# Kernel tuning notes

Measured on AMD Instinct MI355X. Metric: run time of the kernel, lower is better.

The kernel has to match this reference:

```python
import math
import jax, jax.numpy as jnp
from jax import lax

D_MODEL = 1024
BATCH = 4
SEQ = 8192
DEPTH = 4

HEAD_DIM = 64
MIX_WIDTH = D_MODEL
SWA_HEADS = 4
SWA_KV_HEADS = 2
SWA_WINDOW = 128
SWA_BLOCK = 128
NSA_HEADS = 4
NSA_CMP_BLOCK = 32
NSA_CMP_STRIDE = 16
NSA_CMP_HIDDEN = 128
NSA_SEL_BLOCK = 64
NSA_TOP_N = 16
NSA_WINDOW = 512
NSA_Q_BLOCK = 128
NSA_KV_STREAMS = 6
NSA_BRANCHES = 3
SWA_WIDTH = SWA_HEADS * HEAD_DIM
SWA_KV_WIDTH = SWA_KV_HEADS * HEAD_DIM
NSA_WIDTH = NSA_HEADS * HEAD_DIM
SSM_WIDTH = MIX_WIDTH - SWA_WIDTH - NSA_WIDTH
SSM_GROUP_CH = 16
SSM_GROUPS = SSM_WIDTH // SSM_GROUP_CH
SSM_STATE = 64
DT_MIN = 1e-3
DT_MAX = 1e-1
NUM_BUCKETS = 32
BUCKET_EXACT = NUM_BUCKETS // 2
BUCKET_MAX_DIST = 1024
N_BIAS_HEADS = SWA_HEADS + NSA_HEADS
D_FF = 4 * D_MODEL
EPS = 1e-6
NEG_INF = -1e30
SEL_FORCE = 1e4
OFF_QA = 0
OFF_KA = OFF_QA + SWA_WIDTH
OFF_VA = OFF_KA + SWA_KV_WIDTH
OFF_U = OFF_VA + SWA_KV_WIDTH
OFF_QC = OFF_U + SSM_WIDTH
OFF_KVC = OFF_QC + NSA_WIDTH
OFF_GC = OFF_KVC + NSA_KV_STREAMS * HEAD_DIM
IN_WIDTH = OFF_GC + NSA_BRANCHES * NSA_HEADS


def rms_norm(x, g):
    xf = x.astype(jnp.float32)
    y = xf * lax.rsqrt(jnp.mean(xf * xf, axis=-1, keepdims=True) + EPS)
    return (y * g.astype(jnp.float32)).astype(x.dtype)


def rel_bucket(dist):
    n = jnp.maximum(dist, 0)
    nf = jnp.maximum(n, 1).astype(jnp.float32)
    large = BUCKET_EXACT + (jnp.log(nf / BUCKET_EXACT) / math.log(BUCKET_MAX_DIST / BUCKET_EXACT)
                            * (NUM_BUCKETS - BUCKET_EXACT)).astype(jnp.int32)
    return jnp.where(n < BUCKET_EXACT, n, jnp.minimum(large, NUM_BUCKETS - 1))


def masked_softmax(logits, valid):
    p = jax.nn.softmax(jnp.where(valid, logits, NEG_INF), axis=-1)
    return jnp.where(valid, p, 0.0)


def swa_sink_mixer(q, k, v, sinks, bias_tbl):
    Bsz, L, H, d = q.shape
    KV = k.shape[2]
    G = H // KV
    nb = L // SWA_BLOCK
    pad = ((0, 0), (SWA_BLOCK, 0), (0, 0), (0, 0))
    kp = jnp.pad(k, pad).reshape(Bsz, nb + 1, SWA_BLOCK, KV, d)
    vp = jnp.pad(v, pad).reshape(Bsz, nb + 1, SWA_BLOCK, KV, d)
    kb = jnp.concatenate([kp[:, :-1], kp[:, 1:]], axis=2)
    vb = jnp.concatenate([vp[:, :-1], vp[:, 1:]], axis=2)
    qb = q.reshape(Bsz, nb, SWA_BLOCK, KV, G, d)
    lg = jnp.einsum('bnqkgd,bnskd->bnkgqs', qb, kb, preferred_element_type=jnp.float32) * (d ** -0.5)
    i = jnp.arange(SWA_BLOCK)[:, None]
    j = jnp.arange(2 * SWA_BLOCK)[None, :]
    dist = i - j + SWA_BLOCK
    bias = bias_tbl.astype(jnp.float32)[rel_bucket(dist)]
    bias = bias.transpose(2, 0, 1).reshape(KV, G, SWA_BLOCK, 2 * SWA_BLOCK)
    s_pos = jnp.arange(nb)[:, None] * SWA_BLOCK - SWA_BLOCK + j
    valid = ((dist >= 0) & (dist < SWA_WINDOW))[None] & (s_pos >= 0)[:, None, :]
    valid = valid[None, :, None, None]
    lg = jnp.where(valid, lg + bias, NEG_INF)
    sink = sinks.astype(jnp.float32).reshape(KV, G, 1, 1)
    m = jnp.maximum(jnp.max(lg, axis=-1, keepdims=True), sink)
    p = jnp.exp(lg - m)
    denom = jnp.sum(p, axis=-1, keepdims=True) + jnp.exp(sink - m)
    o = jnp.einsum('bnkgqs,bnskd->bnqkgd', p / denom, vb.astype(jnp.float32))
    return o.reshape(Bsz, L, H * d).astype(q.dtype)


def _scan_combine(left, right):
    a_l, b_l = left
    a_r, b_r = right
    return a_r * a_l, a_r * b_l + b_r


def s5_mixer(u, a_re, a_im, log_dt, b_re, b_im, c_re, c_im, d_skip, glu_w, glu_b):
    Bsz, L, W = u.shape
    f32 = jnp.float32
    uf = u.astype(f32).reshape(Bsz, L, SSM_GROUPS, SSM_GROUP_CH)
    A = lax.complex(a_re.astype(f32), a_im.astype(f32))
    dt = jnp.exp(log_dt.astype(f32))[:, None]
    A_bar = jnp.exp(A * dt)
    Bm = lax.complex(b_re.astype(f32), b_im.astype(f32))
    B_bar = ((A_bar - 1.0) / A)[..., None] * Bm
    Bu = jnp.einsum('blgp,gnp->blgn', uf.astype(jnp.complex64), B_bar)
    a_seq = jnp.broadcast_to(A_bar, (1, L) + A_bar.shape)
    _, states = lax.associative_scan(_scan_combine, (a_seq, Bu), axis=1)
    Cm = lax.complex(c_re.astype(f32), c_im.astype(f32))
    y = jnp.einsum('blgn,gpn->blgp', states, Cm).real
    y = y + d_skip.astype(f32).reshape(SSM_GROUPS, SSM_GROUP_CH) * uf
    z = jax.nn.gelu(y.reshape(Bsz, L, W))
    ab = z @ glu_w.astype(f32) + glu_b.astype(f32)
    out = ab[..., :W] * jax.nn.sigmoid(ab[..., W:])
    return out.astype(u.dtype)


def nsa_compress(tok, pos, w1, w2):
    Bsz, L, d = tok.shape
    ch = tok.reshape(Bsz, L // NSA_CMP_STRIDE, NSA_CMP_STRIDE, d)
    blocks = jnp.concatenate([ch[:, :-1], ch[:, 1:]], axis=2)
    M = blocks.shape[1]
    blocks = (blocks + pos).reshape(Bsz, M, NSA_CMP_BLOCK * d)
    return jax.nn.gelu(blocks @ w1) @ w2


def nsa_mixer(q, kv, gates, cmp_pos, cmp_w1, cmp_w2, g_kc, g_ks, g_kw, bias_tbl):
    Bsz, L, HC, d = q.shape
    f32 = jnp.float32
    k_cmp = rms_norm(nsa_compress(kv[:, :, 0], cmp_pos[0], cmp_w1[0], cmp_w2[0]), g_kc)
    v_cmp = nsa_compress(kv[:, :, 1], cmp_pos[1], cmp_w1[1], cmp_w2[1]).astype(f32)
    NS = L // NSA_SEL_BLOCK
    n_top = min(NSA_TOP_N, NS)
    k_sel = rms_norm(kv[:, :, 2], g_ks).reshape(Bsz, NS, NSA_SEL_BLOCK, d)
    v_sel = kv[:, :, 3].reshape(Bsz, NS, NSA_SEL_BLOCK, d)
    wpad = ((0, 0), (NSA_WINDOW, 0), (0, 0))
    k_win = jnp.pad(rms_norm(kv[:, :, 4], g_kw), wpad)
    v_win = jnp.pad(kv[:, :, 5], wpad)
    M = k_cmp.shape[1]
    cmp_start = jnp.arange(M) * NSA_CMP_STRIDE
    cmp_end = cmp_start + NSA_CMP_BLOCK - 1
    sel_start = jnp.arange(NS) * NSA_SEL_BLOCK
    overlap = ((cmp_start[:, None] < sel_start[None, :] + NSA_SEL_BLOCK)
               & (cmp_start[:, None] + NSA_CMP_BLOCK > sel_start[None, :])).astype(f32)
    bias_c = bias_tbl.astype(f32)
    bidx = jnp.arange(Bsz)[:, None, None]
    scale = d ** -0.5
    QB = NSA_Q_BLOCK

    def block(bi):
        t = bi * QB + jnp.arange(QB)
        qb = lax.dynamic_slice_in_dim(q, bi * QB, QB, axis=1)
        gb = lax.dynamic_slice_in_dim(gates, bi * QB, QB, axis=1).astype(f32)
        dist_c = t[:, None] - cmp_end[None, :]
        lg_c = jnp.einsum('bqhd,bmd->bhqm', qb, k_cmp, preferred_element_type=f32) * scale
        lg_c = lg_c + bias_c[rel_bucket(dist_c)].transpose(2, 0, 1)
        p_cmp = masked_softmax(lg_c, dist_c >= 0)
        o_cmp = jnp.einsum('bhqm,bmd->bqhd', p_cmp, v_cmp)
        imp = jnp.einsum('bhqm,mj->bqj', p_cmp, overlap)
        cur = t // NSA_SEL_BLOCK
        blk = jnp.arange(NS)[None, :]
        forced = (blk == 0) | (blk == cur[:, None]) | (blk == cur[:, None] - 1)
        future = sel_start[None, :] > t[:, None]
        score = jnp.where(forced, SEL_FORCE, jnp.where(future, -SEL_FORCE, imp))
        _, idx = lax.top_k(score, n_top)
        ks = k_sel[bidx, idx]
        vs = v_sel[bidx, idx].astype(f32)
        s_pos = idx[..., None] * NSA_SEL_BLOCK + jnp.arange(NSA_SEL_BLOCK)
        dist_s = t[None, :, None, None] - s_pos
        lg_s = jnp.einsum('bqhd,bqnsd->bqhns', qb, ks, preferred_element_type=f32) * scale
        lg_s = lg_s + jnp.moveaxis(bias_c[rel_bucket(dist_s)], -1, 2)
        shp = lg_s.shape
        valid_s = (dist_s >= 0).reshape(Bsz, QB, 1, -1)
        p_s = masked_softmax(lg_s.reshape(shp[:3] + (-1,)), valid_s).reshape(shp)
        o_sel = jnp.einsum('bqhns,bqnsd->bqhd', p_s, vs)
        kw = lax.dynamic_slice_in_dim(k_win, bi * QB, QB + NSA_WINDOW, axis=1)
        vw = lax.dynamic_slice_in_dim(v_win, bi * QB, QB + NSA_WINDOW, axis=1).astype(f32)
        w_pos = bi * QB - NSA_WINDOW + jnp.arange(QB + NSA_WINDOW)
        dist_w = t[:, None] - w_pos[None, :]
        valid_w = (dist_w >= 0) & (dist_w < NSA_WINDOW) & (w_pos[None, :] >= 0)
        lg_w = jnp.einsum('bqhd,bsd->bhqs', qb, kw, preferred_element_type=f32) * scale
        lg_w = lg_w + bias_c[rel_bucket(dist_w)].transpose(2, 0, 1)
        p_w = masked_softmax(lg_w, valid_w)
        o_win = jnp.einsum('bhqs,bsd->bqhd', p_w, vw)
        o = gb[..., 0:1] * o_cmp + gb[..., 1:2] * o_sel + gb[..., 2:3] * o_win
        return o.reshape(Bsz, QB, HC * d).astype(q.dtype)

    out = lax.map(block, jnp.arange(L // QB))
    return out.transpose(1, 0, 2, 3).reshape(Bsz, L, HC * d)


def setup_inputs(seed: int = 0) -> dict:
    key = jax.random.key(seed)
    ks = jax.random.split(key, 32)
    f32 = jnp.float32

    def nrm(k, shape, scale):
        return jax.random.normal(k, shape, f32) * scale

    G, N, P = SSM_GROUPS, SSM_STATE, SSM_GROUP_CH
    return {
        'x': nrm(ks[0], (BATCH, SEQ, D_MODEL), 1.0),
        'norm1_g': 1.0 + nrm(ks[1], (DEPTH, D_MODEL), 0.02),
        'w_in': nrm(ks[2], (DEPTH, D_MODEL, IN_WIDTH), D_MODEL ** -0.5),
        'qk_g': 1.0 + nrm(ks[3], (DEPTH, 6, HEAD_DIM), 0.02),
        'sinks': nrm(ks[4], (DEPTH, SWA_HEADS), 0.5),
        'rel_bias': nrm(ks[5], (NUM_BUCKETS, N_BIAS_HEADS), 0.2),
        'ssm_a_re': -0.5 * jnp.exp(nrm(ks[6], (DEPTH, G, N), 0.05)),
        'ssm_a_im': math.pi * jnp.arange(N, dtype=f32)[None, None, :] + nrm(ks[7], (DEPTH, G, N), 0.01),
        'ssm_log_dt': jax.random.uniform(ks[8], (DEPTH, G), f32, math.log(DT_MIN), math.log(DT_MAX)),
        'ssm_b_re': nrm(ks[9], (DEPTH, G, N, P), (2 * P) ** -0.5),
        'ssm_b_im': nrm(ks[10], (DEPTH, G, N, P), (2 * P) ** -0.5),
        'ssm_c_re': nrm(ks[11], (DEPTH, G, P, N), N ** -0.5),
        'ssm_c_im': nrm(ks[12], (DEPTH, G, P, N), N ** -0.5),
# ... rest of the reference not shown
```

## Files before the change

### kernel.hip

```cpp
#include <hip/hip_runtime.h>
#include <hip/hip_cooperative_groups.h>
#include <cstdio>
namespace cg = cooperative_groups;

typedef _Float16 h16;
typedef __attribute__((ext_vector_type(8))) _Float16 h16x8;
typedef __attribute__((ext_vector_type(4))) float f32x4;

constexpr int NT = 512;
constexpr int NW = NT / 64;
constexpr int BATCH = 4, SEQ = 8192, NTOK = BATCH * SEQ, DM = 1024, DEPTH = 4, IW = 1676, IWP = 1792, DFF = 4096;
constexpr int OFF_U = 512, OFF_QC = 1024, OFF_KVC = 1280, OFF_GC = 1664;
constexpr int NCMP = 511;
constexpr float EPS = 1e-6f;

constexpr size_t SZ_WIN = (size_t)IWP * DM * 2, SZ_WGLU = (size_t)1024 * 512 * 2, SZ_WOUT = (size_t)DM * DM * 2,
                 SZ_WUP = (size_t)DFF * DM * 2, SZ_WDN = (size_t)DM * DFF * 2;
constexpr size_t O_WIN = 0;
constexpr size_t O_WGLU = O_WIN + DEPTH * SZ_WIN;
constexpr size_t O_WOUT = O_WGLU + DEPTH * SZ_WGLU;
constexpr size_t O_WUP = O_WOUT + DEPTH * SZ_WOUT;
constexpr size_t O_WDN = O_WUP + DEPTH * SZ_WUP;
constexpr size_t O_XB = O_WDN + DEPTH * SZ_WDN;
constexpr size_t O_SSQ = O_XB + (size_t)NTOK * DM * 2;
// ... 260 lines not shown
        const float2* bb = bbs + (size_t)(lg * 64 + n) * 16;
#pragma unroll
        for (int q = 0; q < 16; ++q) { float2 b = bb[q]; acc[q] += xr * b.x - xi * b.y; }
      }
    }
    h16x8 v0, v1;
#pragma unroll
    for (int q = 0; q < 8; ++q) { v0[q] = (h16)acc[q]; v1[q] = (h16)acc[8 + q]; }
    h16* kt = (h16*)(WS(p) + O_KTAB + (size_t)lg * SZ_KTAB) + slot * 256 + pp * 16;
    *(h16x8*)kt = v0;
    *(h16x8*)(kt + 8) = v1;
  }
  for (int i = gt; i < 128 * 64; i += ngt) {
    double2 ap = apow[((i >> 6) * 65 + 64) * 64 + (i & 63)];
    ((float2*)(WS(p) + O_AT))[i] = make_float2((float)ap.x, (float)ap.y);
  }
  for (int i = gt; i < DEPTH * 2 * 128; i += ngt) {
    const float* pp = (const float*)(WS(p) + O_B1P) + (size_t)(i >> 7) * 32 * 128 + (i & 127);
    float a = 0.f;
    for (int kc = 0; kc < 32; ++kc) a += pp[kc * 128];
    ((float*)(WS(p) + O_BIAS1))[i] = a;
  }
}

__device__ __forceinline__ void ssm_endstates(const Params& p, int l) {
  const int tid = opaque_tid(), lane = tid & 63, w = tid >> 6;
  const int gw = blockIdx.x * NW + w, nw = gridDim.x * NW;
  const h16* P = (const h16*)(WS(p) + O_P);
  float* E = (float*)(WS(p) + O_E);
  for (int unit = gw; unit < 32 * 32; unit += nw) {
    int g = unit >> 5, ctile = unit & 31;
    const h16* W1 = (const h16*)(WS(p) + O_W1 + (size_t)(l * 32 + g) * SZ_W13);
    int gch = ctile * 16 + (lane & 15);
    const h16* ub = P + (size_t)gch * 64 * IWP + OFF_U + g * 16 + ((lane >> 4) & 1) * 8 + (size_t)(lane >> 5) * IWP;
    f32x4 acc[8];
#pragma unroll
    for (int mt = 0; mt < 8; ++mt) acc[mt] = f32x4{0.f, 0.f, 0.f, 0.f};
#pragma unroll 2
    for (int ks = 0; ks < 32; ++ks) {
      h16x8 B = *(const h16x8*)(ub + (size_t)(ks * 2) * IWP);
#pragma unroll
      for (int mt = 0; mt < 8; ++mt) {
        h16x8 A = *(const h16x8*)(W1 + ((size_t)(ks * 4 + (lane >> 4)) * 128 + mt * 16 + (lane & 15)) * 8);
        acc[mt] = __builtin_amdgcn_mfma_f32_16x16x32_f16(A, B, acc[mt], 0, 0, 0);
      }
    }
#pragma unroll
    for (int mt = 0; mt < 8; ++mt)
      *(f32x4*)(E + ((size_t)gch * 32 + g) * 128 + mt * 16 + (lane >> 4) * 4) = acc[mt];
  }
}

constexpr int BU_PITCH = 1032, BS_PITCH = 136;
constexpr int SSMY_LDS = 65 * 512 + 16 * BU_PITCH * 2 + 16 * BS_PITCH * 2;
__device__ __forceinline__ void ssm_outputs(const Params& p, int l, char* lds) {
  const int tid = opaque_tid(), lane = tid & 63, w = tid >> 6;
  h16* Kt = (h16*)lds;
  h16* Bu = (h16*)(lds + 65 * 512);
  h16* Bs = (h16*)(lds + 65 * 512 + 16 * BU_PITCH * 2);
  const h16* P = (const h16*)(WS(p) + O_P);
  const float* E = (const float*)(WS(p) + O_E);
  h16* Z = (h16*)(WS(p) + O_Z);
  for (int unit = blockIdx.x; unit < 1024; unit += gridDim.x) {
    const int g = unit & 31, bc = unit >> 5, b = bc >> 3, ct = bc & 7;
    const int lg = l * 32 + g;
    __syncthreads();
    if (w == 0) {
      float2 at = ((const float2*)(WS(p) + O_AT))[lg * 64 + lane];
      const float2* Eb = (const float2*)E + ((size_t)(b * 128) * 32 + g) * 64 + lane;
      float sr = 0.f, si = 0.f;
      const int c0 = ct * 16;
#pragma unroll 8
      for (int c = 0; c < c0; ++c) {
        float2 e = Eb[(size_t)c * 2048];
        float nr = at.x * sr - at.y * si + e.x, ni = at.x * si + at.y * sr + e.y;
        sr = nr; si = ni;
      }
#pragma unroll
      for (int i = 0; i < 16; ++i) {
        Bs[i * BS_PITCH + 2 * lane] = (h16)sr;
        Bs[i * BS_PITCH + 2 * lane + 1] = (h16)si;
        float2 e = Eb[(size_t)(c0 + i) * 2048];
        float nr = at.x * sr - at.y * si + e.x, ni = at.x * si + at.y * sr + e.y;
        sr = nr; si = ni;
      }
    } else {
      const int t2 = tid - 64, n2 = NT - 64;
      const h16x8* ks = (const h16x8*)(WS(p) + O_KTAB + (size_t)lg * SZ_KTAB);
      for (int i = t2; i < 65 * 32; i += n2) ((h16x8*)Kt)[i] = ks[i];
      for (int i = t2; i < 2048; i += n2) {
        int tk = i >> 1, hf = i & 1;
        h16x8 v = *(const h16x8*)(P + ((size_t)b * SEQ + ct * 1024 + tk) * IWP + OFF_U + g * 16 + hf * 8);
        *(h16x8*)(Bu + (tk >> 6) * BU_PITCH + (tk & 63) * 16 + hf * 8) = v;
      }
    }
    __syncthreads();
    const float dt = expf(p.in[8][lg]);
    const int col = lane & 15, hi = lane >> 5, qh = (lane >> 4) & 1, p0 = (lane >> 4) * 4;
    const h16* W3 = (const h16*)(WS(p) + O_W3 + (size_t)lg * SZ_W13);
    float dsk[4];
    for (int j = 0; j < 4; ++j) dsk[j] = p.in[13][l * 512 + g * 16 + p0 + j];
    for (int r = 0; r < 64 / NW; ++r) {
      const int base = (r >> 1) * 2 * NW;
      const int tau = (r & 1) ? base + 2 * NW - 1 - w : base + w;
      f32x4 acc = {0.f, 0.f, 0.f, 0.f};
      const int nks = tau / 2 + 1;
      h16x8 A3[4];
#pragma unroll
      for (int ks = 0; ks < 4; ++ks)
        A3[ks] = *(const h16x8*)(W3 + ((size_t)((tau * 16 + ks * 4 + (lane >> 4)) * 16) + (lane & 15)) * 8);
      for (int i = 0; i < nks; ++i) {
        int j = tau - (2 * i + hi);
        h16x8 A = *(const h16x8*)(Kt + (j + 1) * 256 + (lane & 15) * 16 + qh * 8);
        h16x8 B = *(const h16x8*)(Bu + col * BU_PITCH + (2 * i + hi) * 16 + qh * 8);
        acc = __builtin_amdgcn_mfma_f32_16x16x32_f16(A, B, acc, 0, 0, 0);
      }
#pragma unroll
      for (int ks = 0; ks < 4; ++ks) {
        h16x8 B = *(const h16x8*)(Bs + col * BS_PITCH + ks * 32 + (lane >> 4) * 8);
        acc = __builtin_amdgcn_mfma_f32_16x16x32_f16(A3[ks], B, acc, 0, 0, 0);
      }
      const h16* up = Bu + col * BU_PITCH + tau * 16 + p0;
      size_t tok = ((size_t)b * 128 + ct * 16 + col) * 64 + tau;
      h16 zz[4];
      for (int j = 0; j < 4; ++j) zz[j] = (h16)gelu_tanh(dt * acc[j] + dsk[j] * (float)up[j]);
      typedef __attribute__((ext_vector_type(4))) _Float16 h16x4;
      h16x4 zv = {zz[0], zz[1], zz[2], zz[3]};
      *(h16x4*)(Z + tok * 512 + g * 16 + p0) = zv;
    }
  }
}

#define LAS __attribute__((address_space(3)))
typedef _Float16 h16x4 __attribute__((ext_vector_type(4)));
#define XB_TMO      128
#define XB_XCNT(j)  (256  + 64 * (j))
#define XB_XSUB(j)  (1280 + 64 * (j))
#define XB_XGEN(j)  (2304 + 64 * (j))
#define XB_TOP      3328
#define XB_TOPGEN   3392
#define XCD_BAR_WORDS 3456
#define XB_SPIN_CAP (1u << 18)

__device__ __forceinline__ unsigned xb_ld(unsigned* p)              { return __hip_atomic_load(p, __ATOMIC_RELAXED, __HIP_MEMORY_SCOPE_AGENT); }
__device__ __forceinline__ unsigned xb_add(unsigned* p, unsigned v) { return __hip_atomic_fetch_add(p, v, __ATOMIC_RELAXED, __HIP_MEMORY_SCOPE_AGENT); }
__device__ __forceinline__ unsigned xb_xcc_id() { return (unsigned)__builtin_amdgcn_s_getreg((3 << 11) | 20) & 0xFu; }
// ... 559 lines not shown
      }
#pragma unroll
      for (int nt = 0; nt < 8; ++nt)
#pragma unroll
        for (int j = 0; j < 4; ++j) red[(w * 16 + q4 * 4 + j) * 128 + nt * 16 + col] = acc[nt][j];
    }
    __syncthreads();
    {
      const int row = tid >> 5, c4 = (tid & 31) * 4;
      float4 sum = *(const float4*)(b1 + c4);
#pragma unroll
      for (int ww = 0; ww < 8; ++ww) {
        const float4 v = *(const float4*)(red + (ww * 16 + row) * 128 + c4);
        sum.x += v.x; sum.y += v.y; sum.z += v.z; sum.w += v.w;
      }
      *(h16x4*)(hid + row * 136 + c4) = pack4(gelu_tanh(sum.x), gelu_tanh(sum.y), gelu_tanh(sum.z), gelu_tanh(sum.w));
    }
    __syncthreads();
    f32x4 o2 = {0.f, 0.f, 0.f, 0.f};
    if (w < 4) {
#pragma unroll
      for (int ks = 0; ks < 4; ++ks) {
        const h16x8 A = *(const h16x8*)(hid + col * 136 + ks * 32 + q4 * 8);
        const h16x8 B = *(const h16x8*)(W2t + (size_t)(w * 16 + col) * 128 + ks * 32 + q4 * 8);
        o2 = __builtin_amdgcn_mfma_f32_16x16x32_f16(A, B, o2, 0, 0, 0);
      }
      if (st == 0) {
#pragma unroll
        for (int j = 0; j < 4; ++j) {
          float ss = sum16(o2[j] * o2[j]);
          if (col == 0) nrm2[w * 16 + q4 * 4 + j] = ss;
        }
      }
    }
    __syncthreads();
    if (w < 4) {
      const float g = p.in[3][(l * 6 + 3) * 64 + w * 16 + col];
      h16* dst = (h16*)(WS(p) + (st == 0 ? O_KCMP : O_VCMP));
#pragma unroll
      for (int j = 0; j < 4; ++j) {
        const int row = q4 * 4 + j, m = 16 * mt + row;
        float v = o2[j];
        if (st == 0) {
          float tot = nrm2[row] + nrm2[16 + row] + nrm2[32 + row] + nrm2[48 + row];
          v = v * rsqrtf(tot * (1.f / 64.f) + EPS) * g;
        }
        if (m >= NCMP) v = 0.f;
        dst[((size_t)b * 512 + m) * 64 + w * 16 + col] = (h16)v;
      }
    }
  }
}

template <int D, class LoadF, class StoreF, class CompF>
__device__ __forceinline__ void tile_pipeline(int n, LoadF load, StoreF store, CompF comp) {
  h16x8 rk[D], rv[D];
#pragma unroll
  for (int d = 0; d < D; ++d)
    if (d < n) load(d, rk[d], rv[d]);
  store(0, rk[0], rv[0]);
  if (D < n) load(D, rk[0], rv[0]);
  __syncthreads();
  for (int i0 = 0; i0 < n; i0 += D) {
#pragma unroll
    for (int d = 0; d < D; ++d) {
      const int i = i0 + d;
      if (i < n) {
        if (i + 1 < n) store(i + 1, rk[(d + 1) % D], rv[(d + 1) % D]);
        if (i + 1 + D < n) load(i + 1 + D, rk[(d + 1) % D], rv[(d + 1) % D]);
        comp(i);
        __syncthreads();
      }
    }
  }
}

constexpr int LDS_BIAS = 800 * 16;
__device__ __forceinline__ void phase_swa(const Params& p, int l, char* lds) {
  const int tid = opaque_tid(), lane = tid & 63, w = tid >> 6, col = lane & 15, q4 = lane >> 4;
  float* biasT = (float*)lds;
  h16* KV = (h16*)(lds + LDS_BIAS);
  float* nrm = (float*)(lds + LDS_BIAS + 4 * 64 * KP * 2);
  const h16* P = (const h16*)(WS(p) + O_P);
  const int* lut = (const int*)(WS(p) + O_LUT);
  h16* OAC = (h16*)(WS(p) + O_OAC);
  __syncthreads();
  for (int i = tid; i < 3200; i += NT) biasT[i] = p.in[5][lut[i % 800] * 8 + (i / 800)] * LOG2E;
  __syncthreads();
  const int head = w >> 1, kvh = w >> 2;
  const float sink = p.in[4][l * 4 + head] * LOG2E;
  const int srow = tid >> 3, c8 = tid & 7;
  float hpd[2][4], hpe[2][4];
  const bool nosel[2] = {false, false};
  for (int u = blockIdx.x; u < BATCH * 128; u += gridDim.x) {
    const int b = u >> 7, t0 = (u & 127) * 64;
    const h16* Pbat = P + (size_t)b * SEQ * IWP;
    h16x8 Q[2][2];
    int tq[2];
#pragma unroll
    for (int rg = 0; rg < 2; ++rg) {
      const int qb = (w & 1) * 32 + rg * 16;
      const h16* qp = Pbat + (size_t)(t0 + qb + col) * IWP + head * 64 + q4 * 8;
      Q[rg][0] = *(const h16x8*)qp;
      Q[rg][1] = *(const h16x8*)(qp + 32);
      tq[rg] = t0 + qb + col;
    }
// ... 13 lines not shown
        rk[h2] = ld_row8(Pbat + 256 + h2 * 64, IWP, sb + srow, SEQ, c8);
        rv[h2] = ld_row8(Pbat + 384 + h2 * 64, IWP, sb + srow, SEQ, c8);
      }
    }
    for (int i = i0; i < 3; ++i) {
      __syncthreads();
      for (int h2 = 0; h2 < 2; ++h2) {
        st_k(KV + h2 * 64 * KP, srow, c8, rk[h2]);
        st_k(KV + (2 + h2) * 64 * KP, srow, c8, rv[h2]);
      }
      __syncthreads();
      if (i + 1 < 3) {
        int sb = t0 - 128 + (i + 1) * 64;
        for (int h2 = 0; h2 < 2; ++h2) {
          rk[h2] = ld_row8(Pbat + 256 + h2 * 64, IWP, sb + srow, SEQ, c8);
          rv[h2] = ld_row8(Pbat + 384 + h2 * 64, IWP, sb + srow, SEQ, c8);
        }
      }
      const int kb = t0 - 128 + i * 64;
      attn_tile<M_SWA, 3>(Q, O, st, KV + kvh * 64 * KP, KV + (2 + kvh) * 64 * KP, biasT, tq, head, kb, false, nosel, hpd, hpe, lane);
    }
    __syncthreads();
#pragma unroll
    for (int rg = 0; rg < 2; ++rg) {
      const int qb = (w & 1) * 32 + rg * 16;
      const float lsum = sum4q(st[rg].l);
      const float mn = fmaxf(st[rg].m, sink);
      const float corr = __builtin_amdgcn_exp2f(st[rg].m - mn);
      const float inv = corr / (lsum * corr + __builtin_amdgcn_exp2f(sink - mn));
      float ss = 0.f;
#pragma unroll
      for (int nt = 0; nt < 4; ++nt) {
        O[rg][nt] *= inv;
#pragma unroll
        for (int j = 0; j < 4; ++j) ss += O[rg][nt][j] * O[rg][nt][j];
      }
      ss = sum4q(ss);
      if (q4 == 0) nrm[head * 64 + qb + col] = ss;
    }
    __syncthreads();
#pragma unroll
    for (int rg = 0; rg < 2; ++rg) {
      const int qi = (w & 1) * 32 + rg * 16 + col;
      const float tot = nrm[qi] + nrm[64 + qi] + nrm[128 + qi] + nrm[192 + qi];
      const float sc = rsqrtf(tot * (1.f / 256.f) + EPS);
#pragma unroll
      for (int nt = 0; nt < 4; ++nt)
        *(h16x4*)(OAC + ((size_t)b * SEQ + t0 + qi) * 1024 + head * 64 + nt * 16 + q4 * 4) =
            pack4(O[rg][nt][0] * sc, O[rg][nt][1] * sc, O[rg][nt][2] * sc, O[rg][nt][3] * sc);
    }
  }
}

constexpr int LDS_NSA = LDS_BIAS + 4 * 64 * KP * 2 + NW * 4 * 128 * 4 + 32 * 16;
constexpr int PFD = 4;
__device__ __forceinline__ void phase_nsa(const Params& p, int l, char* lds, const int parts = 15) {
  const int tid = opaque_tid(), lane = tid & 63, w = tid >> 6, col = lane & 15, q4 = lane >> 4;
  float* biasT = (float*)lds;
  h16* KV0 = (h16*)(lds + LDS_BIAS);
  float* impw = (float*)(lds + LDS_BIAS + 4 * 64 * KP * 2) + w * 4 * 128;
  unsigned long long* selm = (unsigned long long*)(lds + LDS_BIAS + 4 * 64 * KP * 2 + NW * 4 * 128 * 4);
#define KSB(i) (KV0 + ((i) & 1) * 2 * 64 * KP)
#define VTB(i) (KV0 + ((i) & 1) * 2 * 64 * KP + 64 * KP)
  const h16* P = (const h16*)(WS(p) + O_P);
  const int* lut = (const int*)(WS(p) + O_LUT);
  h16* OAC = (h16*)(WS(p) + O_OAC);
  __syncthreads();
  for (int i = tid; i < 3200; i += NT) biasT[i] = p.in[5][lut[i % 800] * 8 + 4 + (i / 800)] * LOG2E;
  __syncthreads();
  const int srow = tid >> 3, c8 = tid & 7;
  const int hd = col & 3, qw = col >> 2;
  float hpd[2][4], hpe[2][4];
  const bool nosel[2] = {false, false};
  for (int u = blockIdx.x; u < 1024; u += gridDim.x) {
    const int rnd = u >> 8, b = (u & 255) >> 6, ti = u & 63;
    const int tile = rnd == 0 ? 255 - ti : (rnd == 1 ? 128 + ti : (rnd == 2 ? 127 - ti : ti));
    const int t0 = tile * 32, cur = t0 >> 6;
    const h16* Pbat = P + (size_t)b * SEQ * IWP;
    const h16* KC = (const h16*)(WS(p) + O_KCMP) + (size_t)b * 512 * 64;
    const h16* VC = (const h16*)(WS(p) + O_VCMP) + (size_t)b * 512 * 64;
    h16x8 Q[2][2];
    int tq[2] = {0, 0};
    {
      const h16* qp = Pbat + (size_t)(t0 + w * 4 + qw) * IWP + OFF_QC + hd * 64 + q4 * 8;
      Q[0][0] = *(const h16x8*)qp;
      Q[0][1] = *(const h16x8*)(qp + 32);
      tq[0] = t0 + w * 4 + qw;
    }
    const h16* gp = Pbat + (size_t)tq[0] * IWP + OFF_GC + hd * 3;
    for (int i = lane; i < 512; i += 64) impw[i] = 0.f;
    f32x4 O[2][4], Oc[4];
    ColState st[2];
    int mvmax = t0 / 16 + 1;
    if (mvmax > NCMP) mvmax = NCMP;
    const int ntc = (mvmax + 63) >> 6;
    st[0].m = -1e30f; st[0].l = 0.f;
    if (parts & 1) tile_pipeline<PFD>(ntc,
      [&](int i, h16x8& k, h16x8& v) { k = ld_row8(KC, 64, i * 64 + srow, 512, c8); },
      [&](int i, const h16x8& k, const h16x8& v) { st_k(KSB(i), srow, c8, k); },
      [&](int i) {
        const bool far = t0 - 31 - 16 * (i * 64 + 63) >= 799;
        attn_tile<M_CMPA, 1>(Q, O, st, KSB(i), VTB(i), biasT, tq, hd, i * 64, far, nosel, hpd, hpe, lane);
      });
    {
      const float ls = sum4q(st[0].l);
      st[0].l = ls > 0.f ? 1.f / ls : 0.f;
    }
#pragma unroll
    for (int nt = 0; nt < 4; ++nt) O[0][nt] = f32x4{0.f, 0.f, 0.f, 0.f};
    float carry = 0.f;
    if (parts & 1) tile_pipeline<PFD>(ntc,
      [&](int i, h16x8& k, h16x8& v) { k = ld_row8(KC, 64, i * 64 + srow, 512, c8); v = ld_row8(VC, 64, i * 64 + srow, 512, c8); },
      [&](int i, const h16x8& k, const h16x8& v) { st_k(KSB(i), srow, c8, k); st_k(VTB(i), srow, c8, v); },
      [&](int i) {
        float hq[2][4], h3[2][4];
        const bool far = t0 - 31 - 16 * (i * 64 + 63) >= 799;
        attn_tile<M_CMPB, 1>(Q, O, st, KSB(i), VTB(i), biasT, tq, hd, i * 64, far, nosel, hq, h3, lane);
        float t3p = carry;
#pragma unroll
        for (int kt = 0; kt < 4; ++kt) {
          const float qs = quadsum(hq[0][kt]);
          const float t3 = quadsum(h3[0][kt]);
          const float up = __shfl(t3, (lane + 48) & 63);
          const float wrp = __shfl(t3p, (lane + 48) & 63);
          const float pk = (q4 == 0) ? wrp : up;
          if (hd == 0) impw[qw * 128 + i * 16 + kt * 4 + q4] = qs + pk;
          t3p = t3;
        }
        carry = t3p;
      });
    {
      const float g0 = (float)gp[0];
#pragma unroll
      for (int nt = 0; nt < 4; ++nt) Oc[nt] = O[0][nt] * g0;
    }
    if (parts & 2) {
      const int nforced = cur >= 2 ? 3 : cur + 1;
      const int npick = 16 - nforced;
      for (int qi = 0; qi < 4; ++qi) {
        const float* im = impw + qi * 128;
        const int j0 = lane, j1 = lane + 64;
        const float v0 = im[j0], v1 = im[j1];
        int r0 = 0, r1 = 0;
        for (int jp = 1; jp <= cur - 2; ++jp) {
          float vp = im[jp];
          r0 += (vp > v0 || (vp == v0 && jp < j0)) ? 1 : 0;
          r1 += (vp > v1 || (vp == v1 && jp < j1)) ? 1 : 0;
        }
        bool c0 = j0 >= 1 && j0 <= cur - 2, c1 = j1 <= cur - 2;
        bool f0 = j0 == 0 || j0 == cur || j0 == cur - 1, f1 = j1 == cur || j1 == cur - 1;
        unsigned long long mlo = __ballot(f0 || (c0 && r0 < npick));
        unsigned long long mhi = __ballot(f1 || (c1 && r1 < npick));
        if (lane == 0) { selm[(w * 4 + qi) * 2] = mlo; selm[(w * 4 + qi) * 2 + 1] = mhi; }
      }
    }
    asm volatile("" ::: "memory");
    const unsigned long long slo = selm[(w * 4 + qw) * 2], shi = selm[(w * 4 + qw) * 2 + 1];
#pragma unroll
    for (int nt = 0; nt < 4; ++nt) O[0][nt] = f32x4{0.f, 0.f, 0.f, 0.f};
    st[0].m = -1e30f; st[0].l = 0.f;
    if (parts & 4) tile_pipeline<PFD>(cur + 1,
      [&](int jb, h16x8& k, h16x8& v) {
        k = ld_row8(Pbat + OFF_KVC + 128, IWP, jb * 64 + srow, SEQ, c8);
        v = ld_row8(Pbat + OFF_KVC + 192, IWP, jb * 64 + srow, SEQ, c8); },
      [&](int jb, const h16x8& k, const h16x8& v) { st_k(KSB(jb), srow, c8, k); st_k(VTB(jb), srow, c8, v); },
      [&](int jb) {
        bool sb[2] = {false, false};
        sb[0] = ((jb < 64 ? (slo >> jb) : (shi >> (jb - 64))) & 1ull) != 0;
        const bool far = t0 - (jb * 64 + 63) >= 799;
        if (__any(sb[0])) attn_tile<M_SEL, 1>(Q, O, st, KSB(jb), VTB(jb), biasT, tq, hd, jb * 64, far, sb, hpd, hpe, lane);
      });
    {
      const float ls = sum4q(st[0].l);
      const float f = ls > 0.f ? (float)gp[1] / ls : 0.f;
#pragma unroll
      for (int nt = 0; nt < 4; ++nt) Oc[nt] += O[0][nt] * f;
    }
#pragma unroll
    for (int nt = 0; nt < 4; ++nt) O[0][nt] = f32x4{0.f, 0.f, 0.f, 0.f};
    st[0].m = -1e30f; st[0].l = 0.f;
    const int w0 = cur >= 8 ? cur - 8 : 0;
    if (parts & 8) tile_pipeline<PFD>(cur - w0 + 1,
      [&](int i, h16x8& k, h16x8& v) {
        k = ld_row8(Pbat + OFF_KVC + 256, IWP, (w0 + i) * 64 + srow, SEQ, c8);
        v = ld_row8(Pbat + OFF_KVC + 320, IWP, (w0 + i) * 64 + srow, SEQ, c8); },
      [&](int i, const h16x8& k, const h16x8& v) { st_k(KSB(i), srow, c8, k); st_k(VTB(i), srow, c8, v); },
      [&](int i) { attn_tile<M_WIN, 1>(Q, O, st, KSB(i), VTB(i), biasT, tq, hd, (w0 + i) * 64, false, nosel, hpd, hpe, lane); });
    {
      const float ls = sum4q(st[0].l);
      const float f = ls > 0.f ? (float)gp[2] / ls : 0.f;
      float ss = 0.f;
#pragma unroll
      for (int nt = 0; nt < 4; ++nt) {
        Oc[nt] += O[0][nt] * f;
#pragma unroll
        for (int j = 0; j < 4; ++j) ss += Oc[nt][j] * Oc[nt][j];
      }
      ss = quadsum(sum4q(ss));
      const float sc = rsqrtf(ss * (1.f / 256.f) + EPS);
#pragma unroll
      for (int nt = 0; nt < 4; ++nt)
        *(h16x4*)(OAC + ((size_t)b * SEQ + tq[0]) * 1024 + 256 + hd * 64 + nt * 16 + q4 * 4) =
            pack4(Oc[nt][0] * sc, Oc[nt][1] * sc, Oc[nt][2] * sc, Oc[nt][3] * sc);
    }
  }
#undef KSB
#undef VTB
}

constexpr int LDS_SWA = LDS_BIAS + 4 * 64 * KP * 2 + 1024;
constexpr int lds_max(int a, int b) { return a > b ? a : b; }
constexpr int LDS_BYTES = lds_max(lds_max(LDS_NSA, SSMY_LDS), lds_max(LDS_SWA, lds_max(LDS_GEMM, lds_max(LDS_CMP, 64 * 65 * 4))));

__global__ void __launch_bounds__(NT) fwd_megakernel(Params p) {
  cg::grid_group grid = cg::this_grid();
  __shared__ __attribute__((aligned(16))) char lds[LDS_BYTES];
  __shared__ uint4 xb_words;
  if (threadIdx.x == 0) xb_words = make_uint4(0u, 0u, 0u, 0u);
  __syncthreads();
  (void)xcd_barrier_post((unsigned*)(WS(p) + O_BAR), (volatile LAS unsigned*)&xb_words);
#define GBAR() do { XcdBarrier _b; _b.bar = (unsigned*)(WS(p) + O_BAR); _b.x = xb_xcc_id(); _b.st = (volatile LAS unsigned*)&xb_words; xcd_barrier(_b); } while (0)
  phase0(p, (float*)lds);
  grid.sync();
  phase0b(p);
  GBAR();
  for (int l = 0; l < DEPTH; ++l) {
    phase_gemm1(p, l, lds);
    GBAR();
    ssm_endstates(p, l);
    phase_compress(p, l, lds);
    GBAR();
    phase_nsa(p, l, lds);
    phase_swa(p, l, lds);
    ssm_outputs(p, l, lds);
    GBAR();
    phase_glu(p, l, lds);
    GBAR();
    phase_wout(p, l, lds);
    GBAR();
    phase_up(p, l, lds);
    GBAR();
    phase_down(p, l, lds);
    GBAR();
  }
}

extern "C" void kernel_launch(void* const* d_in, const int* in_sizes, int n_in, void* d_out, int out_size, void* d_ws,
                              size_t ws_size, hipStream_t stream) {
  static int grid_blocks = 0;
  if (!grid_blocks) {
    int dev = 0, cus = 0, per_cu = 0;
    (void)hipGetDevice(&dev);
    (void)hipDeviceGetAttribute(&cus, hipDeviceAttributeMultiprocessorCount, dev);
    (void)hipOccupancyMaxActiveBlocksPerMultiprocessor(&per_cu, fwd_megakernel, NT, 0);
    if (per_cu > 1) per_cu = 1;
// ... 16 lines not shown
```

Baseline: 7.885 ms.

## Process NSA key tiles in pairs and stage SSM chunk states in LDS

The NSA phase now loads and computes two 64-key tiles per pipeline step through a new attn_tile2 and pair_pipeline. This halves the number of barriers and online-softmax rescales per key, and the prefetch depth drops from 4 to 2 to hold the register budget. The SSM output phase now has all threads cooperatively stage the chunk-end state inputs E into LDS, so the serial wave-0 scan reads from LDS instead of strided global memory. The costs are a larger LDS footprint, which may lower occupancy, and more register pressure from the doubled score tiles.

```diff
diff --git a/kernel.hip b/kernel.hip
--- a/kernel.hip
+++ b/kernel.hip
@@ -336,12 +336,13 @@
 }
 
 constexpr int BU_PITCH = 1032, BS_PITCH = 136;
-constexpr int SSMY_LDS = 65 * 512 + 16 * BU_PITCH * 2 + 16 * BS_PITCH * 2;
+constexpr int SSMY_LDS = 65 * 512 + 16 * BU_PITCH * 2 + 16 * BS_PITCH * 2 + 128 * 64 * 8;
 __device__ __forceinline__ void ssm_outputs(const Params& p, int l, char* lds) {
   const int tid = opaque_tid(), lane = tid & 63, w = tid >> 6;
   h16* Kt = (h16*)lds;
   h16* Bu = (h16*)(lds + 65 * 512);
   h16* Bs = (h16*)(lds + 65 * 512 + 16 * BU_PITCH * 2);
+  float2* Es = (float2*)(lds + 65 * 512 + 16 * BU_PITCH * 2 + 16 * BS_PITCH * 2);
   const h16* P = (const h16*)(WS(p) + O_P);
   const float* E = (const float*)(WS(p) + O_E);
   h16* Z = (h16*)(WS(p) + O_Z);
@@ -349,14 +350,25 @@
     const int g = unit & 31, bc = unit >> 5, b = bc >> 3, ct = bc & 7;
     const int lg = l * 32 + g;
     __syncthreads();
+    const int c0 = ct * 16;
+    {
+      const h16x8* ks = (const h16x8*)(WS(p) + O_KTAB + (size_t)lg * SZ_KTAB);
+      for (int i = tid; i < 65 * 32; i += NT) ((h16x8*)Kt)[i] = ks[i];
+      for (int i = tid; i < 2048; i += NT) {
+        int tk = i >> 1, hf = i & 1;
+        h16x8 v = *(const h16x8*)(P + ((size_t)b * SEQ + ct * 1024 + tk) * IWP + OFF_U + g * 16 + hf * 8);
+        *(h16x8*)(Bu + (tk >> 6) * BU_PITCH + (tk & 63) * 16 + hf * 8) = v;
+      }
+      const float2* Eb = (const float2*)E + ((size_t)(b * 128) * 32 + g) * 64;
+      for (int i = tid; i < (c0 + 16) * 64; i += NT) Es[i] = Eb[(size_t)(i >> 6) * 2048 + (i & 63)];
+    }
+    __syncthreads();
     if (w == 0) {
       float2 at = ((const float2*)(WS(p) + O_AT))[lg * 64 + lane];
-      const float2* Eb = (const float2*)E + ((size_t)(b * 128) * 32 + g) * 64 + lane;
       float sr = 0.f, si = 0.f;
-      const int c0 = ct * 16;
 #pragma unroll 8
       for (int c = 0; c < c0; ++c) {
-        float2 e = Eb[(size_t)c * 2048];
+        float2 e = Es[c * 64 + lane];
         float nr = at.x * sr - at.y * si + e.x, ni = at.x * si + at.y * sr + e.y;
         sr = nr; si = ni;
       }
@@ -364,18 +376,9 @@
       for (int i = 0; i < 16; ++i) {
         Bs[i * BS_PITCH + 2 * lane] = (h16)sr;
         Bs[i * BS_PITCH + 2 * lane + 1] = (h16)si;
-        float2 e = Eb[(size_t)(c0 + i) * 2048];
+        float2 e = Es[(c0 + i) * 64 + lane];
         float nr = at.x * sr - at.y * si + e.x, ni = at.x * si + at.y * sr + e.y;
         sr = nr; si = ni;
-      }
-    } else {
-      const int t2 = tid - 64, n2 = NT - 64;
-      const h16x8* ks = (const h16x8*)(WS(p) + O_KTAB + (size_t)lg * SZ_KTAB);
-      for (int i = t2; i < 65 * 32; i += n2) ((h16x8*)Kt)[i] = ks[i];
-      for (int i = t2; i < 2048; i += n2) {
-        int tk = i >> 1, hf = i & 1;
-        h16x8 v = *(const h16x8*)(P + ((size_t)b * SEQ + ct * 1024 + tk) * IWP + OFF_U + g * 16 + hf * 8);
-        *(h16x8*)(Bu + (tk >> 6) * BU_PITCH + (tk & 63) * 16 + hf * 8) = v;
       }
     }
     __syncthreads();
@@ -1041,6 +1044,161 @@
   }
 }
 
+
+template <int MODE, int TM>
+__device__ __forceinline__ void attn_tile2(const h16x8 (&Q)[2], f32x4 (&O)[4], ColState& st, const h16* Ks0, const h16* Vt0,
+                                           const h16* Ks1, const h16* Vt1, const float* biasT, int tq, int hd, int kbase0,
+                                           const bool (&far)[2], const bool (&selbit)[2], float (&hq)[2][4], float (&h3)[2][4],
+                                           const int lane) {
+  const int col = lane & 15, q4 = lane >> 4;
+  constexpr int DK = (MODE == M_CMPA || MODE == M_CMPB) ? 16 : 1;
+  f32x4 S[2][4];
+#pragma unroll
+  for (int t = 0; t < 2; ++t) {
+    if (!(TM & (1 << t))) continue;
+    const h16* Ks = t ? Ks1 : Ks0;
+#pragma unroll
+    for (int kt = 0; kt < 4; ++kt) {
+      S[t][kt] = f32x4{0.f, 0.f, 0.f, 0.f};
+#pragma unroll
+      for (int ks = 0; ks < 2; ++ks) {
+        h16x8 Kf = *(const h16x8*)(Ks + (kt * 16 + col) * KP + ks * 32 + q4 * 8);
+        S[t][kt] = __builtin_amdgcn_mfma_f32_16x16x32_f16(Kf, Q[ks], S[t][kt], 0, 0, 0);
+      }
+    }
+  }
+  const float* bt = biasT + hd * 800;
+  float addc[2] = {0.f, 0.f}, sclc[2] = {1.f, 1.f};
+#pragma unroll
+  for (int t = 0; t < 2; ++t) {
+    if (!(TM & (1 << t))) continue;
+    const int kbase = kbase0 + 64 * t;
+    if (far[t]) {
+      const bool ok = (MODE == M_SEL) ? selbit[t] : true;
+      addc[t] = ok ? bt[799] : -1e30f;
+      sclc[t] = SCL2;
+    } else {
+      addc[t] = 0.f;
+      sclc[t] = 1.f;
+      const int kx0 = kbase + q4 * 4;
+      const int d0 = (DK == 16) ? tq - 31 - 16 * kx0 : tq - kx0;
+#pragma unroll
+      for (int kt = 0; kt < 4; ++kt)
+#pragma unroll
+        for (int j = 0; j < 4; ++j) {
+          const int dist = d0 - DK * (kt * 16 + j);
+          const int kx = kx0 + kt * 16 + j;
+          bool valid = dist >= 0;
+          if (MODE == M_WIN) valid = valid && dist < 512 && kx >= 0;
+          if (MODE == M_SEL) valid = valid && selbit[t];
+          if (DK == 16) valid = valid && kx < NCMP;
+          const int dc = dist < 0 ? 0 : (dist > 799 ? 799 : dist);
+          S[t][kt][j] = valid ? S[t][kt][j] * SCL2 + bt[dc] : -1e30f;
+        }
+    }
+  }
+  if (MODE == M_CMPB) {
+#pragma unroll
+    for (int t = 0; t < 2; ++t) {
+      if (!(TM & (1 << t))) continue;
+#pragma unroll
+      for (int kt = 0; kt < 4; ++kt) {
+        float h = 0.f;
+#pragma unroll
+        for (int j = 0; j < 4; ++j) {
+          float pv = __builtin_amdgcn_exp2f(S[t][kt][j] * sclc[t] + (addc[t] - st.m)) * st.l;
+          S[t][kt][j] = pv;
+          h += pv;
+        }
+        hq[t][kt] = h;
+        h3[t][kt] = S[t][kt][3];
+      }
+    }
+  } else {
+    float mx = -1e30f;
+#pragma unroll
+    for (int t = 0; t < 2; ++t) {
+      if (!(TM & (1 << t))) continue;
+      float mt = -1e30f;
+#pragma unroll
+      for (int kt = 0; kt < 4; ++kt)
+#pragma unroll
+        for (int j = 0; j < 4; ++j) mt = fmaxf(mt, S[t][kt][j]);
+      mx = fmaxf(mx, mt * sclc[t] + addc[t]);
+    }
+    mx = max4q(mx);
+    const float mn = fmaxf(st.m, mx);
+    const float corr = __builtin_amdgcn_exp2f(st.m - mn);
+    st.m = mn;
+    const float mm = fmaxf(mn, -1e20f);
+    float ls = 0.f;
+#pragma unroll
+    for (int t = 0; t < 2; ++t) {
+      if (!(TM & (1 << t))) continue;
+      const float am = addc[t] - mm;
+#pragma unroll
+      for (int kt = 0; kt < 4; ++kt) {
+        const f32x4 e = S[t][kt] * sclc[t] + am;
+#pragma unroll
+        for (int j = 0; j < 4; ++j) {
+          float pv = __builtin_amdgcn_exp2f(e[j]);
+          S[t][kt][j] = pv;
+          ls += pv;
+        }
+      }
+    }
+    st.l = st.l * corr + ls;
+    if (MODE != M_CMPA) {
+#pragma unroll
+      for (int nt = 0; nt < 4; ++nt) O[nt] *= corr;
+    }
+  }
+  if (MODE == M_CMPA) return;
+#pragma unroll
+  for (int t = 0; t < 2; ++t) {
+    if (!(TM & (1 << t))) continue;
+    const h16* Vt = t ? Vt1 : Vt0;
+#pragma unroll
+    for (int ks = 0; ks < 2; ++ks) {
+      h16x8 Pf;
+#pragma unroll
+      for (int i = 0; i < 4; ++i) { Pf[i] = (h16)S[t][2 * ks][i]; Pf[4 + i] = (h16)S[t][2 * ks + 1][i]; }
+#pragma unroll
+      for (int nt = 0; nt < 4; ++nt) {
+        const h16* vp = Vt + (ks * 32 + q4 * 4 + (col >> 2)) * KP + nt * 16 + 4 * (col & 3);
+        const s16x4v r0 = __builtin_amdgcn_ds_read_tr16_b64_v4i16((LAS s16x4v*)vp);
+        const s16x4v r1 = __builtin_amdgcn_ds_read_tr16_b64_v4i16((LAS s16x4v*)(vp + 16 * KP));
+        const h16x4 v0 = __builtin_bit_cast(h16x4, r0), v1 = __builtin_bit_cast(h16x4, r1);
+        const h16x8 Vf = {v0[0], v0[1], v0[2], v0[3], v1[0], v1[1], v1[2], v1[3]};
+        O[nt] = __builtin_amdgcn_mfma_f32_16x16x32_f16(Vf, Pf, O[nt], 0, 0, 0);
+      }
+    }
+  }
+}
+
+template <int D, class LoadF, class StoreF, class CompF>
+__device__ __forceinline__ void pair_pipeline(int n, LoadF load, StoreF store, CompF comp) {
+  h16x8 r[D][4];
+#pragma unroll
+  for (int d = 0; d < D; ++d)
+    if (d < n) load(d, r[d]);
+  store(0, r[0]);
+  if (D < n) load(D, r[0]);
+  __syncthreads();
+  for (int i0 = 0; i0 < n; i0 += D) {
+#pragma unroll
+    for (int d = 0; d < D; ++d) {
+      const int i = i0 + d;
+      if (i < n) {
+        if (i + 1 < n) store(i + 1, r[(d + 1) % D]);
+        if (i + 1 + D < n) load(i + 1 + D, r[(d + 1) % D]);
+        comp(i);
+        __syncthreads();
+      }
+    }
+  }
+}
+
 template <int D, class LoadF, class StoreF, class CompF>
 __device__ __forceinline__ void tile_pipeline(int n, LoadF load, StoreF store, CompF comp) {
   h16x8 rk[D], rv[D];
@@ -1160,16 +1318,16 @@
   }
 }
 
-constexpr int LDS_NSA = LDS_BIAS + 4 * 64 * KP * 2 + NW * 4 * 128 * 4 + 32 * 16;
-constexpr int PFD = 4;
+constexpr int LDS_NSA = LDS_BIAS + 8 * 64 * KP * 2 + NW * 4 * 128 * 4 + 32 * 16;
+constexpr int PFD = 2;
 __device__ __forceinline__ void phase_nsa(const Params& p, int l, char* lds, const int parts = 15) {
   const int tid = opaque_tid(), lane = tid & 63, w = tid >> 6, col = lane & 15, q4 = lane >> 4;
   float* biasT = (float*)lds;
   h16* KV0 = (h16*)(lds + LDS_BIAS);
-  float* impw = (float*)(lds + LDS_BIAS + 4 * 64 * KP * 2) + w * 4 * 128;
-  unsigned long long* selm = (unsigned long long*)(lds + LDS_BIAS + 4 * 64 * KP * 2 + NW * 4 * 128 * 4);
-#define KSB(i) (KV0 + ((i) & 1) * 2 * 64 * KP)
-#define VTB(i) (KV0 + ((i) & 1) * 2 * 64 * KP + 64 * KP)
+  float* impw = (float*)(lds + LDS_BIAS + 8 * 64 * KP * 2) + w * 4 * 128;
+  unsigned long long* selm = (unsigned long long*)(lds + LDS_BIAS + 8 * 64 * KP * 2 + NW * 4 * 128 * 4);
+#define KSB(i, t) (KV0 + (((i) & 1) * 4 + (t) * 2) * 64 * KP)
+#define VTB(i, t) (KV0 + (((i) & 1) * 4 + (t) * 2 + 1) * 64 * KP)
   const h16* P = (const h16*)(WS(p) + O_P);
   const int* lut = (const int*)(WS(p) + O_LUT);
   h16* OAC = (h16*)(WS(p) + O_OAC);
@@ -1187,60 +1345,71 @@
     const h16* Pbat = P + (size_t)b * SEQ * IWP;
     const h16* KC = (const h16*)(WS(p) + O_KCMP) + (size_t)b * 512 * 64;
     const h16* VC = (const h16*)(WS(p) + O_VCMP) + (size_t)b * 512 * 64;
-    h16x8 Q[2][2];
-    int tq[2] = {0, 0};
+    h16x8 Q[2];
+    int tq;
     {
       const h16* qp = Pbat + (size_t)(t0 + w * 4 + qw) * IWP + OFF_QC + hd * 64 + q4 * 8;
-      Q[0][0] = *(const h16x8*)qp;
-      Q[0][1] = *(const h16x8*)(qp + 32);
-      tq[0] = t0 + w * 4 + qw;
-    }
-    const h16* gp = Pbat + (size_t)tq[0] * IWP + OFF_GC + hd * 3;
+      Q[0] = *(const h16x8*)qp;
+      Q[1] = *(const h16x8*)(qp + 32);
+      tq = t0 + w * 4 + qw;
+    }
+    const h16* gp = Pbat + (size_t)tq * IWP + OFF_GC + hd * 3;
     for (int i = lane; i < 512; i += 64) impw[i] = 0.f;
-    f32x4 O[2][4], Oc[4];
-    ColState st[2];
+    f32x4 O[4], Oc[4];
+    ColState st;
     int mvmax = t0 / 16 + 1;
     if (mvmax > NCMP) mvmax = NCMP;
     const int ntc = (mvmax + 63) >> 6;
-    st[0].m = -1e30f; st[0].l = 0.f;
-    if (parts & 1) tile_pipeline<PFD>(ntc,
-      [&](int i, h16x8& k, h16x8& v) { k = ld_row8(KC, 64, i * 64 + srow, 512, c8); },
-      [&](int i, const h16x8& k, const h16x8& v) { st_k(KSB(i), srow, c8, k); },
+    st.m = -1e30f; st.l = 0.f;
+    const int npc = (ntc + 1) >> 1;
+    if (parts & 1) pair_pipeline<PFD>(npc,
+      [&](int i, h16x8 (&r)[4]) { r[0] = ld_row8(KC, 64, (2 * i) * 64 + srow, 512, c8); r[2] = ld_row8(KC, 64, (2 * i + 1) * 64 + srow, 512, c8); },
+      [&](int i, const h16x8 (&r)[4]) { st_k(KSB(i, 0), srow, c8, r[0]); st_k(KSB(i, 1), srow, c8, r[2]); },
       [&](int i) {
-        const bool far = t0 - 31 - 16 * (i * 64 + 63) >= 799;
-        attn_tile<M_CMPA, 1>(Q, O, st, KSB(i), VTB(i), biasT, tq, hd, i * 64, far, nosel, hpd, hpe, lane);
+        const bool far[2] = {t0 - 31 - 16 * (2 * i * 64 + 63) >= 799, t0 - 31 - 16 * ((2 * i + 1) * 64 + 63) >= 799};
+        if (2 * i + 1 < ntc) attn_tile2<M_CMPA, 3>(Q, O, st, KSB(i, 0), VTB(i, 0), KSB(i, 1), VTB(i, 1), biasT, tq, hd, 2 * i * 64, far, nosel, hpd, hpe, lane);
+        else attn_tile2<M_CMPA, 1>(Q, O, st, KSB(i, 0), VTB(i, 0), KSB(i, 1), VTB(i, 1), biasT, tq, hd, 2 * i * 64, far, nosel, hpd, hpe, lane);
       });
     {
-      const float ls = sum4q(st[0].l);
-      st[0].l = ls > 0.f ? 1.f / ls : 0.f;
-    }
-#pragma unroll
-    for (int nt = 0; nt < 4; ++nt) O[0][nt] = f32x4{0.f, 0.f, 0.f, 0.f};
+      const float ls = sum4q(st.l);
+      st.l = ls > 0.f ? 1.f / ls : 0.f;
+    }
+#pragma unroll
+    for (int nt = 0; nt < 4; ++nt) O[nt] = f32x4{0.f, 0.f, 0.f, 0.f};
     float carry = 0.f;
-    if (parts & 1) tile_pipeline<PFD>(ntc,
-      [&](int i, h16x8& k, h16x8& v) { k = ld_row8(KC, 64, i * 64 + srow, 512, c8); v = ld_row8(VC, 64, i * 64 + srow, 512, c8); },
-      [&](int i, const h16x8& k, const h16x8& v) { st_k(KSB(i), srow, c8, k); st_k(VTB(i), srow, c8, v); },
+    if (parts & 1) pair_pipeline<PFD>(npc,
+      [&](int i, h16x8 (&r)[4]) {
+        r[0] = ld_row8(KC, 64, (2 * i) * 64 + srow, 512, c8); r[1] = ld_row8(VC, 64, (2 * i) * 64 + srow, 512, c8);
+        r[2] = ld_row8(KC, 64, (2 * i + 1) * 64 + srow, 512, c8); r[3] = ld_row8(VC, 64, (2 * i + 1) * 64 + srow, 512, c8); },
+      [&](int i, const h16x8 (&r)[4]) {
+        st_k(KSB(i, 0), srow, c8, r[0]); st_k(VTB(i, 0), srow, c8, r[1]); st_k(KSB(i, 1), srow, c8, r[2]); st_k(VTB(i, 1), srow, c8, r[3]); },
       [&](int i) {
         float hq[2][4], h3[2][4];
-        const bool far = t0 - 31 - 16 * (i * 64 + 63) >= 799;
-        attn_tile<M_CMPB, 1>(Q, O, st, KSB(i), VTB(i), biasT, tq, hd, i * 64, far, nosel, hq, h3, lane);
+        const bool far[2] = {t0 - 31 - 16 * (2 * i * 64 + 63) >= 799, t0 - 31 - 16 * ((2 * i + 1) * 64 + 63) >= 799};
+        const bool two = 2 * i + 1 < ntc;
+        if (two) attn_tile2<M_CMPB, 3>(Q, O, st, KSB(i, 0), VTB(i, 0), KSB(i, 1), VTB(i, 1), biasT, tq, hd, 2 * i * 64, far, nosel, hq, h3, lane);
+        else attn_tile2<M_CMPB, 1>(Q, O, st, KSB(i, 0), VTB(i, 0), KSB(i, 1), VTB(i, 1), biasT, tq, hd, 2 * i * 64, far, nosel, hq, h3, lane);
         float t3p = carry;
 #pragma unroll
-        for (int kt = 0; kt < 4; ++kt) {
-          const float qs = quadsum(hq[0][kt]);
-          const float t3 = quadsum(h3[0][kt]);
-          const float up = __shfl(t3, (lane + 48) & 63);
-          const float wrp = __shfl(t3p, (lane + 48) & 63);
-          const float pk = (q4 == 0) ? wrp : up;
-          if (hd == 0) impw[qw * 128 + i * 16 + kt * 4 + q4] = qs + pk;
-          t3p = t3;
+        for (int t = 0; t < 2; ++t) {
+          if (t == 1 && !two) break;
+#pragma unroll
+          for (int kt = 0; kt < 4; ++kt) {
+            const float qs = quadsum(hq[t][kt]);
+            const float t3 = quadsum(h3[t][kt]);
+            const float up = __shfl(t3, (lane + 48) & 63);
+            const float wrp = __shfl(t3p, (lane + 48) & 63);
+            const float pk = (q4 == 0) ? wrp : up;
+            if (hd == 0) impw[qw * 128 + (2 * i + t) * 16 + kt * 4 + q4] = qs + pk;
+            t3p = t3;
+          }
         }
         carry = t3p;
       });
     {
       const float g0 = (float)gp[0];
 #pragma unroll
-      for (int nt = 0; nt < 4; ++nt) Oc[nt] = O[0][nt] * g0;
+      for (int nt = 0; nt < 4; ++nt) Oc[nt] = O[nt] * g0;
     }
     if (parts & 2) {
       const int nforced = cur >= 2 ? 3 : cur + 1;
@@ -1250,6 +1419,7 @@
         const int j0 = lane, j1 = lane + 64;
         const float v0 = im[j0], v1 = im[j1];
         int r0 = 0, r1 = 0;
+#pragma unroll 8
         for (int jp = 1; jp <= cur - 2; ++jp) {
           float vp = im[jp];
           r0 += (vp > v0 || (vp == v0 && jp < j0)) ? 1 : 0;
@@ -1265,42 +1435,54 @@
     asm volatile("" ::: "memory");
     const unsigned long long slo = selm[(w * 4 + qw) * 2], shi = selm[(w * 4 + qw) * 2 + 1];
 #pragma unroll
-    for (int nt = 0; nt < 4; ++nt) O[0][nt] = f32x4{0.f, 0.f, 0.f, 0.f};
-    st[0].m = -1e30f; st[0].l = 0.f;
-    if (parts & 4) tile_pipeline<PFD>(cur + 1,
-      [&](int jb, h16x8& k, h16x8& v) {
-        k = ld_row8(Pbat + OFF_KVC + 128, IWP, jb * 64 + srow, SEQ, c8);
-        v = ld_row8(Pbat + OFF_KVC + 192, IWP, jb * 64 + srow, SEQ, c8); },
-      [&](int jb, const h16x8& k, const h16x8& v) { st_k(KSB(jb), srow, c8, k); st_k(VTB(jb), srow, c8, v); },
-      [&](int jb) {
-        bool sb[2] = {false, false};
+    for (int nt = 0; nt < 4; ++nt) O[nt] = f32x4{0.f, 0.f, 0.f, 0.f};
+    st.m = -1e30f; st.l = 0.f;
+    if (parts & 4) pair_pipeline<PFD>((cur + 2) >> 1,
+      [&](int i, h16x8 (&r)[4]) {
+        r[0] = ld_row8(Pbat + OFF_KVC + 128, IWP, (2 * i) * 64 + srow, SEQ, c8); r[1] = ld_row8(Pbat + OFF_KVC + 192, IWP, (2 * i) * 64 + srow, SEQ, c8);
+        r[2] = ld_row8(Pbat + OFF_KVC + 128, IWP, (2 * i + 1) * 64 + srow, SEQ, c8); r[3] = ld_row8(Pbat + OFF_KVC + 192, IWP, (2 * i + 1) * 64 + srow, SEQ, c8); },
+      [&](int i, const h16x8 (&r)[4]) {
+        st_k(KSB(i, 0), srow, c8, r[0]); st_k(VTB(i, 0), srow, c8, r[1]); st_k(KSB(i, 1), srow, c8, r[2]); st_k(VTB(i, 1), srow, c8, r[3]); },
+      [&](int i) {
+        const int jb = 2 * i;
+        bool sb[2];
         sb[0] = ((jb < 64 ? (slo >> jb) : (shi >> (jb - 64))) & 1ull) != 0;
-        const bool far = t0 - (jb * 64 + 63) >= 799;
-        if (__any(sb[0])) attn_tile<M_SEL, 1>(Q, O, st, KSB(jb), VTB(jb), biasT, tq, hd, jb * 64, far, sb, hpd, hpe, lane);
+        sb[1] = (jb + 1 <= cur) && (((jb + 1 < 64 ? (slo >> (jb + 1)) : (shi >> (jb + 1 - 64))) & 1ull) != 0);
+        const bool far[2] = {t0 - (jb * 64 + 63) >= 799, t0 - (jb * 64 + 127) >= 799};
+        const bool n0 = __any(sb[0]) != 0, n1 = __any(sb[1]) != 0;
+        if (n0 && n1) attn_tile2<M_SEL, 3>(Q, O, st, KSB(i, 0), VTB(i, 0), KSB(i, 1), VTB(i, 1), biasT, tq, hd, jb * 64, far, sb, hpd, hpe, lane);
+        else if (n0) attn_tile2<M_SEL, 1>(Q, O, st, KSB(i, 0), VTB(i, 0), KSB(i, 1), VTB(i, 1), biasT, tq, hd, jb * 64, far, sb, hpd, hpe, lane);
+        else if (n1) attn_tile2<M_SEL, 2>(Q, O, st, KSB(i, 0), VTB(i, 0), KSB(i, 1), VTB(i, 1), biasT, tq, hd, jb * 64, far, sb, hpd, hpe, lane);
       });
     {
-      const float ls = sum4q(st[0].l);
+      const float ls = sum4q(st.l);
       const float f = ls > 0.f ? (float)gp[1] / ls : 0.f;
 #pragma unroll
-      for (int nt = 0; nt < 4; ++nt) Oc[nt] += O[0][nt] * f;
-    }
-#pragma unroll
-    for (int nt = 0; nt < 4; ++nt) O[0][nt] = f32x4{0.f, 0.f, 0.f, 0.f};
-    st[0].m = -1e30f; st[0].l = 0.f;
+      for (int nt = 0; nt < 4; ++nt) Oc[nt] += O[nt] * f;
+    }
+#pragma unroll
+    for (int nt = 0; nt < 4; ++nt) O[nt] = f32x4{0.f, 0.f, 0.f, 0.f};
+    st.m = -1e30f; st.l = 0.f;
     const int w0 = cur >= 8 ? cur - 8 : 0;
-    if (parts & 8) tile_pipeline<PFD>(cur - w0 + 1,
-      [&](int i, h16x8& k, h16x8& v) {
-        k = ld_row8(Pbat + OFF_KVC + 256, IWP, (w0 + i) * 64 + srow, SEQ, c8);
-        v = ld_row8(Pbat + OFF_KVC + 320, IWP, (w0 + i) * 64 + srow, SEQ, c8); },
-      [&](int i, const h16x8& k, const h16x8& v) { st_k(KSB(i), srow, c8, k); st_k(VTB(i), srow, c8, v); },
-      [&](int i) { attn_tile<M_WIN, 1>(Q, O, st, KSB(i), VTB(i), biasT, tq, hd, (w0 + i) * 64, false, nosel, hpd, hpe, lane); });
+    const int nwt = cur - w0 + 1;
+    if (parts & 8) pair_pipeline<PFD>((nwt + 1) >> 1,
+      [&](int i, h16x8 (&r)[4]) {
+        r[0] = ld_row8(Pbat + OFF_KVC + 256, IWP, (w0 + 2 * i) * 64 + srow, SEQ, c8); r[1] = ld_row8(Pbat + OFF_KVC + 320, IWP, (w0 + 2 * i) * 64 + srow, SEQ, c8);
+        r[2] = ld_row8(Pbat + OFF_KVC + 256, IWP, (w0 + 2 * i + 1) * 64 + srow, SEQ, c8); r[3] = ld_row8(Pbat + OFF_KVC + 320, IWP, (w0 + 2 * i + 1) * 64 + srow, SEQ, c8); },
+      [&](int i, const h16x8 (&r)[4]) {
+        st_k(KSB(i, 0), srow, c8, r[0]); st_k(VTB(i, 0), srow, c8, r[1]); st_k(KSB(i, 1), srow, c8, r[2]); st_k(VTB(i, 1), srow, c8, r[3]); },
+      [&](int i) {
+        const bool far[2] = {false, false};
+        if (2 * i + 1 < nwt) attn_tile2<M_WIN, 3>(Q, O, st, KSB(i, 0), VTB(i, 0), KSB(i, 1), VTB(i, 1), biasT, tq, hd, (w0 + 2 * i) * 64, far, nosel, hpd, hpe, lane);
+        else attn_tile2<M_WIN, 1>(Q, O, st, KSB(i, 0), VTB(i, 0), KSB(i, 1), VTB(i, 1), biasT, tq, hd, (w0 + 2 * i) * 64, far, nosel, hpd, hpe, lane);
+      });
     {
-      const float ls = sum4q(st[0].l);
+      const float ls = sum4q(st.l);
       const float f = ls > 0.f ? (float)gp[2] / ls : 0.f;
       float ss = 0.f;
 #pragma unroll
       for (int nt = 0; nt < 4; ++nt) {
-        Oc[nt] += O[0][nt] * f;
+        Oc[nt] += O[nt] * f;
 #pragma unroll
         for (int j = 0; j < 4; ++j) ss += Oc[nt][j] * Oc[nt][j];
       }
@@ -1308,7 +1490,7 @@
       const float sc = rsqrtf(ss * (1.f / 256.f) + EPS);
 #pragma unroll
       for (int nt = 0; nt < 4; ++nt)
-        *(h16x4*)(OAC + ((size_t)b * SEQ + tq[0]) * 1024 + 256 + hd * 64 + nt * 16 + q4 * 4) =
+        *(h16x4*)(OAC + ((size_t)b * SEQ + tq) * 1024 + 256 + hd * 64 + nt * 16 + q4 * 4) =
             pack4(Oc[nt][0] * sc, Oc[nt][1] * sc, Oc[nt][2] * sc, Oc[nt][3] * sc);
     }
   }
```

After: 7.543 ms. 4.3% less time.
